# Performance work log

Measured on AMD Instinct MI355X. Metric: run time of the kernel, lower is better.

Reference implementation:

```python
"""Hybrid bidirectional encoder trunk, two layers, applied with shared weights to two request batches.

Inputs: x_prompt (BATCH, SEQ, D_MODEL), x_sample (DEC_BATCH, DEC_SEQ, D_MODEL), plus per-layer weights.
Outputs: (y_prompt (BATCH, SEQ, D_MODEL), y_sample (DEC_BATCH, DEC_SEQ, D_MODEL)).
Even layers: one combined input projection split into bidirectional gated linear attention (GLA, chunked,
low-rank decay gates, 4 heads) and FNet Fourier mixing (4 channel groups), concatenated into one output projection.
Odd layers: grouped-query softmax attention with QK RMS-norm and 2-D axial rotary positions, 128-query blocks.
Every layer is followed by a SwiGLU FFN; all sub-layers are pre-RMSNorm residual.
"""
import jax, jax.numpy as jnp
from jax import lax
import numpy as np

D_MODEL = 1024
BATCH = 8
SEQ = 4096
DEPTH = 2
DEC_BATCH = 8
DEC_SEQ = 2048

GRID_W = 64
NORM_EPS = 1e-6
GLA_HEADS = 4
GLA_DK = 64
GLA_DV = 128
GLA_RANK = 16
GLA_GATE_NORM = 16.0
GLA_CHUNK = 64
FNET_GROUPS = 4
FNET_GW = 128
ATTN_HEADS = 8
KV_HEADS = 2
HEAD_DIM = 128
ROPE_THETA = 10000.0
Q_BLOCK = 128
FFN_HIDDEN = -(-8 * D_MODEL // (3 * 256)) * 256
AB_IN = 2 * GLA_HEADS * GLA_DK + 2 * GLA_HEADS * GLA_DV + 2 * GLA_RANK + FNET_GROUPS * FNET_GW
AB_OUT = GLA_HEADS * GLA_DV + FNET_GROUPS * FNET_GW
C_IN = (ATTN_HEADS + 2 * KV_HEADS) * HEAD_DIM


def rms_norm(x, gain):
    xf = x.astype(jnp.float32)
    y = xf * lax.rsqrt(jnp.mean(xf * xf, axis=-1, keepdims=True) + NORM_EPS)
    return (y * gain.astype(jnp.float32)).astype(x.dtype)


def gla_direction(q, k, v, g):
    b_, s_, h_, dk = q.shape
    dv = v.shape[-1]
    n = s_ // GLA_CHUNK
    qc = q.reshape(b_, n, GLA_CHUNK, h_, dk)
    kc = k.reshape(b_, n, GLA_CHUNK, h_, dk)
    vc = v.reshape(b_, n, GLA_CHUNK, h_, dv)
    gc = g.reshape(b_, n, GLA_CHUNK, h_, dk)
    bcum = jnp.cumsum(gc, axis=2)
    q_in = qc * jnp.exp(bcum)
    k_in = kc * jnp.exp(-bcum)
    lower = jnp.tril(jnp.ones((GLA_CHUNK, GLA_CHUNK), dtype=bool))
    att = jnp.where(lower, jnp.einsum('bnihd,bnjhd->bnhij', q_in, k_in), 0.0)
    o_intra = jnp.einsum('bnhij,bnjhe->bnihe', att, vc)
    b_last = bcum[:, :, -1]
    d_state = jnp.einsum('bnjhd,bnjhe->bnhde', kc * jnp.exp(b_last[:, :, None] - bcum), vc)

    def step(state, inp):
        ds, dec = inp
        return dec[..., None] * state + ds, state

    init = jnp.zeros((b_, h_, dk, dv), jnp.float32)
    _, s_prev = lax.scan(step, init, (jnp.moveaxis(d_state, 1, 0), jnp.moveaxis(jnp.exp(b_last), 1, 0)))
    s_prev = jnp.moveaxis(s_prev, 0, 1)
    o_inter = jnp.einsum('bnihd,bnhde->bnihe', q_in, s_prev)
    return (o_intra + o_inter).reshape(b_, s_, h_, dv)


def ab_mixer(x, norm_g, w_in, up_f, bias_f, up_b, bias_b, out_g, w_out):
    b_, s_, _ = x.shape
    f32 = jnp.float32
    h = rms_norm(x, norm_g)
    sizes = [GLA_HEADS * GLA_DK, GLA_HEADS * GLA_DK, GLA_HEADS * GLA_DV, GLA_HEADS * GLA_DV, GLA_RANK, GLA_RANK]
    cuts = [int(c) for c in np.cumsum(sizes)]
    q, k, v, r, lf, lb, f = jnp.split(h @ w_in, cuts, axis=-1)
    q = q.astype(f32).reshape(b_, s_, GLA_HEADS, GLA_DK) * (GLA_DK ** -0.5)
    k = k.astype(f32).reshape(b_, s_, GLA_HEADS, GLA_DK)
    v = v.astype(f32).reshape(b_, s_, GLA_HEADS, GLA_DV)
    g_f = (jax.nn.log_sigmoid(lf.astype(f32) @ up_f.astype(f32) + bias_f.astype(f32)) / GLA_GATE_NORM).reshape(b_, s_, GLA_HEADS, GLA_DK)
    g_b = (jax.nn.log_sigmoid(lb.astype(f32) @ up_b.astype(f32) + bias_b.astype(f32)) / GLA_GATE_NORM).reshape(b_, s_, GLA_HEADS, GLA_DK)
    o_f = gla_direction(q, k, v, g_f)
    o_b = jnp.flip(gla_direction(jnp.flip(q, 1), jnp.flip(k, 1), jnp.flip(v, 1), jnp.flip(g_b, 1)), 1)
    o = rms_norm(o_f + o_b, out_g).reshape(b_, s_, GLA_HEADS * GLA_DV) * jax.nn.silu(r.astype(f32))
    fg = f.astype(f32).reshape(b_, s_, FNET_GROUPS, FNET_GW)
    fo = jnp.real(jnp.fft.fft2(fg, axes=(1, 3), norm='ortho')).reshape(b_, s_, FNET_GROUPS * FNET_GW)
    mixed = jnp.concatenate([o, fo], axis=-1).astype(x.dtype) @ w_out
    return x + mixed


def axial_angles(s_):
    rows = s_ // GRID_W
    row_idx = jnp.repeat(jnp.arange(rows), GRID_W).astype(jnp.float32)
    col_idx = jnp.tile(jnp.arange(GRID_W), rows).astype(jnp.float32)
    half = HEAD_DIM // 2
    inv = ROPE_THETA ** (-jnp.arange(0, half, 2, dtype=jnp.float32) / half)
    return row_idx[:, None] * inv[None, :], col_idx[:, None] * inv[None, :]


def rope_rotate(x, ang):
    m = ang.shape[-1]
    x1, x2 = x[..., :m], x[..., m:]
    c = jnp.cos(ang)[:, None, :]
    s = jnp.sin(ang)[:, None, :]
    return jnp.concatenate([x1 * c - x2 * s, x2 * c + x1 * s], axis=-1)


def apply_axial_rope(x, ang_row, ang_col):
    half = HEAD_DIM // 2
    xf = x.astype(jnp.float32)
    out = jnp.concatenate([rope_rotate(xf[..., :half], ang_row), rope_rotate(xf[..., half:], ang_col)], axis=-1)
    return out.astype(x.dtype)


def c_mixer(x, norm_g, w_in, qn_g, kn_g, w_out):
    b_, s_, _ = x.shape
    h = rms_norm(x, norm_g)
    q, k, v = jnp.split(h @ w_in, [ATTN_HEADS * HEAD_DIM, (ATTN_HEADS + KV_HEADS) * HEAD_DIM], axis=-1)
    q = rms_norm(q.reshape(b_, s_, ATTN_HEADS, HEAD_DIM), qn_g)
    k = rms_norm(k.reshape(b_, s_, KV_HEADS, HEAD_DIM), kn_g)
    v = v.reshape(b_, s_, KV_HEADS, HEAD_DIM)
    ang_row, ang_col = axial_angles(s_)
    q = apply_axial_rope(q, ang_row, ang_col)
    k = apply_axial_rope(k, ang_row, ang_col)
    group = ATTN_HEADS // KV_HEADS
    nblk = s_ // Q_BLOCK
    qb = jnp.moveaxis(q.reshape(b_, nblk, Q_BLOCK, KV_HEADS, group, HEAD_DIM), 1, 0)
    scale = HEAD_DIM ** -0.5

    def block(qblk):
        sc = jnp.einsum('bqkgd,bskd->bkgqs', qblk, k).astype(jnp.float32) * scale
        pr = jax.nn.softmax(sc, axis=-1).astype(v.dtype)
        return jnp.einsum('bkgqs,bskd->bqkgd', pr, v)

    o = lax.map(block, qb)
    o = jnp.moveaxis(o, 0, 1).reshape(b_, s_, ATTN_HEADS * HEAD_DIM)
    return x + o @ w_out


def swiglu_ffn(x, norm_g, w_gate, w_up, w_down):
    h = rms_norm(x, norm_g)
    return x + (jax.nn.silu(h @ w_gate) * (h @ w_up)) @ w_down


def trunk(x, ab_norm, ab_w_in, gla_up_f, gla_bias_f, gla_up_b, gla_bias_b, gla_out_norm, ab_w_out,
          c_norm, c_w_in, c_q_norm, c_k_norm, c_w_out, ffn_norm, ffn_w_gate, ffn_w_up, ffn_w_down):
    for i in range(DEPTH):
        j = i // 2
        if i % 2 == 0:
            x = ab_mixer(x, ab_norm[j], ab_w_in[j], gla_up_f[j], gla_bias_f[j], gla_up_b[j], gla_bias_b[j],
                         gla_out_norm[j], ab_w_out[j])
        else:
            x = c_mixer(x, c_norm[j], c_w_in[j], c_q_norm[j], c_k_norm[j], c_w_out[j])
        x = swiglu_ffn(x, ffn_norm[i], ffn_w_gate[i], ffn_w_up[i], ffn_w_down[i])
    return x


def setup_inputs(seed: int = 0) -> dict:
    key = jax.random.key(seed)
    ks = jax.random.split(key, 24)
    ne = (DEPTH + 1) // 2
    no = DEPTH // 2
    f32 = jnp.float32

    def nrm(k, shape, scale):
        return jax.random.normal(k, shape, f32) * scale

    def gain(k, shape):
        return 1.0 + 0.01 * jax.random.normal(k, shape, f32)

    return {
        'x_prompt': nrm(ks[0], (BATCH, SEQ, D_MODEL), 1.0),
        'x_sample': nrm(ks[1], (DEC_BATCH, DEC_SEQ, D_MODEL), 1.0),
        'ab_norm': gain(ks[2], (ne, D_MODEL)),
        'ab_w_in': nrm(ks[3], (ne, D_MODEL, AB_IN), D_MODEL ** -0.5),
        'gla_up_f': nrm(ks[4], (ne, GLA_RANK, GLA_HEADS * GLA_DK), GLA_RANK ** -0.5),
        'gla_bias_f': nrm(ks[5], (ne, GLA_HEADS * GLA_DK), 0.1),
        'gla_up_b': nrm(ks[6], (ne, GLA_RANK, GLA_HEADS * GLA_DK), GLA_RANK ** -0.5),
        'gla_bias_b': nrm(ks[7], (ne, GLA_HEADS * GLA_DK), 0.1),
        'gla_out_norm': gain(ks[8], (ne, GLA_DV)),
        'ab_w_out': nrm(ks[9], (ne, AB_OUT, D_MODEL), AB_OUT ** -0.5),
        'c_norm': gain(ks[10], (no, D_MODEL)),
        'c_w_in': nrm(ks[11], (no, D_MODEL, C_IN), D_MODEL ** -0.5),
        'c_q_norm': gain(ks[12], (no, HEAD_DIM)),
        'c_k_norm': gain(ks[13], (no, HEAD_DIM)),
        'c_w_out': nrm(ks[14], (no, ATTN_HEADS * HEAD_DIM, D_MODEL), (ATTN_HEADS * HEAD_DIM) ** -0.5),
        'ffn_norm': gain(ks[15], (DEPTH, D_MODEL)),
        'ffn_w_gate': nrm(ks[16], (DEPTH, D_MODEL, FFN_HIDDEN), D_MODEL ** -0.5),
        'ffn_w_up': nrm(ks[17], (DEPTH, D_MODEL, FFN_HIDDEN), D_MODEL ** -0.5),
        'ffn_w_down': nrm(ks[18], (DEPTH, FFN_HIDDEN, D_MODEL), FFN_HIDDEN ** -0.5),
    }


def reference(x_prompt, x_sample, ab_norm, ab_w_in, gla_up_f, gla_bias_f, gla_up_b, gla_bias_b, gla_out_norm,
              ab_w_out, c_norm, c_w_in, c_q_norm, c_k_norm, c_w_out, ffn_norm, ffn_w_gate, ffn_w_up, ffn_w_down):
    y_prompt = trunk(x_prompt, ab_norm, ab_w_in, gla_up_f, gla_bias_f, gla_up_b, gla_bias_b, gla_out_norm, ab_w_out,
                     c_norm, c_w_in, c_q_norm, c_k_norm, c_w_out, ffn_norm, ffn_w_gate, ffn_w_up, ffn_w_down)
    y_sample = trunk(x_sample, ab_norm, ab_w_in, gla_up_f, gla_bias_f, gla_up_b, gla_bias_b, gla_out_norm, ab_w_out,
                     c_norm, c_w_in, c_q_norm, c_k_norm, c_w_out, ffn_norm, ffn_w_gate, ffn_w_up, ffn_w_down)
    return (y_prompt, y_sample)
```

## Files before the change

kernel.hip:

```cpp
#include <hip/hip_runtime.h>
#include <hip/hip_cooperative_groups.h>
#include <cstdio>
#include <cstdint>
namespace cg = cooperative_groups;
#define DEVI __device__ __forceinline__
namespace pg8 {
#define PG8_LAS __attribute__((address_space(3)))
typedef unsigned short bf16_t;
typedef short bf16x8 __attribute__((ext_vector_type(8)));
typedef float f32x4 __attribute__((ext_vector_type(4)));
typedef unsigned u32x4 __attribute__((ext_vector_type(4)));
constexpr int BM = 256, BK = 64, HALF = 128, HTB = HALF * BK * 2  , STAGE_BYTES = 8 * HTB, NXCD = 8, WGM = 8;

__host__ __device__ __forceinline__ int lds_byte(int r, int c) { const int st = (r >> 4) * 2 + (c >> 5), rr = r & 15, cc = c & 31, ob = rr * 64 + cc * 2; return st * 1024 + (ob ^ (((ob >> 9) & 1) << 5)); }
__host__ __device__ __forceinline__ void stage_rc(int b, int& R, int& C) { const int st = b / 1024, sb = b % 1024, swz = sb ^ (((sb >> 9) & 1) << 5); R = (st >> 1) * 16 + swz / 64; C = (st & 1) * 32 + (swz % 64) / 2; }
__host__ __device__ __forceinline__ int perm32(int rho) { const int n = rho >> 4, i = rho & 15; return 8 * (i >> 2) + 4 * n + (i & 3); }

struct Unit { int pm, pn; };
struct Gemm { const bf16_t* A; const bf16_t* Bt; int M, N, K; };

struct StaticOrder {
    int nM, nN, nwg, G, c;
    __host__ __device__ void init(int M, int N, int G_, int c_) { nM = M / BM; nN = N / BM; nwg = nM * nN; G = G_; c = c_; }
    __host__ __device__ bool next(int i, Unit& u) const {
// ... 132 lines not shown
typedef short bf16x8 __attribute__((ext_vector_type(8)));
typedef float f32x4 __attribute__((ext_vector_type(4)));
typedef float f32x16 __attribute__((ext_vector_type(16)));
typedef unsigned u32x4 __attribute__((ext_vector_type(4)));
typedef unsigned u32x2 __attribute__((ext_vector_type(2)));
typedef float f32x2_t __attribute__((ext_vector_type(2)));
typedef __bf16 bf16x2_t __attribute__((ext_vector_type(2)));

constexpr int TP = 32768, TS = 16384, TT = TP + TS, DM = 1024, FFH = 2816, SP = 4096, SS = 2048;
constexpr float EPS = 1e-6f;
constexpr size_t MiB = 1u << 20;
constexpr size_t WS_CTL = 0, CTL_BYTES = 64 * 1024;
constexpr size_t WS_ROPE = 1 * MiB;
constexpr size_t WS_W_AB1 = 2 * MiB;
constexpr size_t WS_W_FT = 6 * MiB;
constexpr size_t WS_W_ABO = 8 * MiB;
constexpr size_t WS_W_GU0 = 10 * MiB;
constexpr size_t WS_W_D0 = 21 * MiB;
constexpr size_t WS_W_QKV = 27 * MiB;
constexpr size_t WS_W_CO = 30 * MiB;
constexpr size_t WS_W_GU1 = 32 * MiB;
constexpr size_t WS_W_D1 = 43 * MiB;
constexpr size_t WS_DEC = 49 * MiB;
constexpr size_t WS_C4 = 51 * MiB, WS_S4 = 67 * MiB;
constexpr size_t WS_C2 = 83 * MiB, WS_S2 = 87 * MiB;
constexpr size_t WS_PCP = 91 * MiB, WS_PSP = 107 * MiB;
constexpr size_t WS_PCS = 123 * MiB, WS_PSS = 131 * MiB;
constexpr size_t WS_SSQ = 1 * MiB + 256 * 1024;
constexpr size_t WS_XBA = 51 * MiB;
constexpr size_t WS_XBB = 147 * MiB;
constexpr size_t WS_H = WS_XBB;
constexpr size_t WS_BIG = 243 * MiB;
constexpr size_t WS_QKVR = WS_BIG;
constexpr size_t WS_G = WS_BIG + 144 * MiB;
constexpr size_t WS_FOLDF = WS_BIG;
constexpr size_t WS_FOLDG = WS_BIG + 4 * MiB;
constexpr size_t WS_ACT = WS_BIG;
constexpr size_t WS_Q = WS_BIG, WS_K = WS_BIG + 96 * MiB, WS_V = WS_BIG + 120 * MiB, WS_AO = WS_BIG + 144 * MiB;
constexpr size_t WS_END = WS_BIG + 264 * MiB;
constexpr size_t OUT_YTPC = 0, OUT_YTPS = 32 * MiB, OUT_YTSC = 64 * MiB, OUT_YTSS = 80 * MiB, OUT_DST = 96 * MiB;

DEVI float bf2f(bf16_t x) { return __uint_as_float(((unsigned)x) << 16); }
DEVI unsigned pk2(float lo, float hi) { f32x2_t v = {lo, hi}; bf16x2_t b = __builtin_convertvector(v, bf16x2_t); return __builtin_bit_cast(unsigned, b); }
DEVI bf16_t f2bf(float f) { return (bf16_t)(pk2(f, 0.f) & 0xffffu); }
DEVI u32x4 pk8(f32x4 a, f32x4 b) { u32x4 w; w.x = pk2(a[0], a[1]); w.y = pk2(a[2], a[3]); w.z = pk2(b[0], b[1]); w.w = pk2(b[2], b[3]); return w; }
DEVI float wave_sum(float v) {
#pragma unroll
    for (int o = 1; o < 64; o <<= 1) v += __shfl_xor(v, o);
    return v;
}
DEVI float logsig(float z) { return fminf(z, 0.f) - __logf(1.f + __expf(-fabsf(z))); }
DEVI float silu(float z) { return z * __builtin_amdgcn_rcpf(1.f + __expf(-z)); }

struct RotOrder { pg8::StaticOrder S;
    DEVI bool next(int i, pg8::Unit& u) const { if (!S.next(i, u)) return false; u.pn = (u.pn + ((u.pm >> 3) % 3)) & 7; return true; }
    DEVI void a_ready(const pg8::Unit&) const {}
    DEVI void done(const pg8::Unit&) const {} };
enum { EM_AB1, EM_AB1T, EM_FNETP, EM_FNETS, EM_RESIN, EM_RES, EM_GLU, EM_QKV };
template <int MODE, bool NEXT = false> struct Epi {
    static constexpr bool PERM = true, AFTER_DRAIN = false;
    bf16_t* O0; bf16_t* O1; bf16_t* O2; float* F0; const float* X0; const float* X1; const float* B0; const float* B1;
    const float* SQI; float* SQO; bf16_t* XBN; const float* GN;
    DEVI float rstd_of(int row) const { return rsqrtf(SQI[row] * (1.f / 1024.f) + EPS); }
    DEVI void operator()(const f32x4 (&acc)[2][2][4][2], const pg8::Unit& u, int wr, int wc, int fr, int fq) const {
        const int rbase = u.pm * 256 + wr * 64 + fr, cb = wc * 32 + 8 * fq;
        f32x4 ga[2][2];
        if constexpr (NEXT) {
#pragma unroll
            for (int bj = 0; bj < 2; ++bj) { ga[bj][0] = *(const f32x4*)(GN + u.pn * 256 + bj * 128 + cb); ga[bj][1] = *(const f32x4*)(GN + u.pn * 256 + bj * 128 + cb + 4); } }
        if constexpr (MODE == EM_AB1T) {
#pragma unroll
            for (int bj = 0; bj < 2; ++bj) { const f32x4 s0 = *(const f32x4*)(SQI + u.pn * 256 + bj * 128 + cb), s1 = *(const f32x4*)(SQI + u.pn * 256 + bj * 128 + cb + 4);
#pragma unroll
                for (int j = 0; j < 4; ++j) { ga[bj][0][j] = rsqrtf(s0[j] * (1.f / 1024.f) + EPS); ga[bj][1][j] = rsqrtf(s1[j] * (1.f / 1024.f) + EPS); } } }
        float rsv[2][4];
        if constexpr (MODE == EM_AB1 || MODE == EM_GLU || MODE == EM_QKV) {
#pragma unroll
            for (int ai = 0; ai < 2; ++ai)
#pragma unroll
                for (int m = 0; m < 4; ++m) rsv[ai][m] = SQI[rbase + ai * 128 + m * 16];
#pragma unroll
            for (int ai = 0; ai < 2; ++ai)
#pragma unroll
                for (int m = 0; m < 4; ++m) rsv[ai][m] = rsqrtf(rsv[ai][m] * (1.f / 1024.f) + EPS);
        }
#pragma unroll
        for (int ai = 0; ai < 2; ++ai)
#pragma unroll
            for (int m = 0; m < 4; ++m) {
                const int row = rbase + ai * 128 + m * 16;
                float rs = 1.f, ssq = 0.f;
                if constexpr (MODE == EM_AB1 || MODE == EM_GLU || MODE == EM_QKV) rs = rsv[ai][m];
                if constexpr (MODE == EM_GLU) {
                    const f32x4 g0 = acc[ai][0][m][0] * rs, g1 = acc[ai][0][m][1] * rs, u0 = acc[ai][1][m][0] * rs, u1 = acc[ai][1][m][1] * rs;
                    f32x4 a, b;
#pragma unroll
                    for (int j = 0; j < 4; ++j) { a[j] = silu(g0[j]) * u0[j]; b[j] = silu(g1[j]) * u1[j]; }
                    *(u32x4*)(O0 + (size_t)row * FFH + u.pn * 128 + cb) = pk8(a, b);
                } else {
#pragma unroll
                    for (int bj = 0; bj < 2; ++bj) {
                        f32x4 v0 = acc[ai][bj][m][0] * rs, v1 = acc[ai][bj][m][1] * rs;
                        const int c = bj * 128 + cb;
                        if constexpr (MODE == EM_AB1T) { v0 = v0 * ga[bj][0]; v1 = v1 * ga[bj][1]; }
                        if constexpr (MODE == EM_AB1) {
                            if (u.pn < 6) { *(u32x4*)(O0 + (size_t)row * 1536 + u.pn * 256 + c) = pk8(v0, v1); }
                            else { const int dir = u.pn - 6; const float* bias = dir ? B1 : B0;
                                const f32x4 b0 = *(const f32x4*)(bias + c), b1 = *(const f32x4*)(bias + c + 4);
                                f32x4 a, b;
#pragma unroll
                                for (int j = 0; j < 4; ++j) { a[j] = logsig(v0[j] + b0[j]) * 0.0625f; b[j] = logsig(v1[j] + b1[j]) * 0.0625f; }
                                float* gp = F0 + (size_t)row * 512 + dir * 256 + c; *(f32x4*)gp = a; *(f32x4*)(gp + 4) = b; }
                        } else if constexpr (MODE == EM_AB1T) {
                            const int cc = row, t0 = u.pn * 256;
                            bf16_t* dst;
                            if (t0 < TP) { const int b = t0 >> 12, s = (t0 & 4095) + c; dst = O0 + (size_t)(cc >> 9) * (4096 * 4096) + (size_t)(b * 512 + (cc & 511)) * 4096 + s; }
                            else { const int tt = t0 - TP, b = tt >> 11, s = (tt & 2047) + c; dst = O1 + (size_t)(cc >> 9) * (4096 * 2048) + (size_t)(b * 512 + (cc & 511)) * 2048 + s; }
                            *(u32x4*)dst = pk8(v0, v1);
                        } else if constexpr (MODE == EM_FNETP) {
                            *(u32x4*)(O0 + ((size_t)(u.pn >> 1) * 2048 + row) * 512 + (u.pn & 1) * 256 + c) = pk8(v0, v1);
                        } else if constexpr (MODE == EM_FNETS) {
                            *(u32x4*)(O0 + ((size_t)(u.pn >> 1) * 1024 + row) * 512 + (u.pn & 1) * 256 + c) = pk8(v0, v1);
                        } else if constexpr (MODE == EM_RESIN) {
                            const float* xp = (row < TP ? X0 + (size_t)row * 1024 : X1 + (size_t)(row - TP) * 1024) + u.pn * 256 + c;
                            float* op = F0 + (size_t)row * 1024 + u.pn * 256 + c;
                            const f32x4 x0 = *(const f32x4*)xp + v0, x1 = *(const f32x4*)(xp + 4) + v1;
                            *(f32x4*)op = x0; *(f32x4*)(op + 4) = x1;
                            if constexpr (NEXT) { ssq += (x0[0] * x0[0] + x0[1] * x0[1]) + (x0[2] * x0[2] + x0[3] * x0[3]) + (x1[0] * x1[0] + x1[1] * x1[1]) + (x1[2] * x1[2] + x1[3] * x1[3]);
                                *(u32x4*)(XBN + (size_t)row * 1024 + u.pn * 256 + c) = pk8(x0 * ga[bj][0], x1 * ga[bj][1]); }
                        } else if constexpr (MODE == EM_RES) {
                            float* op = F0 + (size_t)row * 1024 + u.pn * 256 + c;
                            const f32x4 x0 = *(const f32x4*)op + v0, x1 = *(const f32x4*)(op + 4) + v1;
                            *(f32x4*)op = x0; *(f32x4*)(op + 4) = x1;
                            if constexpr (NEXT) { ssq += (x0[0] * x0[0] + x0[1] * x0[1]) + (x0[2] * x0[2] + x0[3] * x0[3]) + (x1[0] * x1[0] + x1[1] * x1[1]) + (x1[2] * x1[2] + x1[3] * x1[3]);
                                *(u32x4*)(XBN + (size_t)row * 1024 + u.pn * 256 + c) = pk8(x0 * ga[bj][0], x1 * ga[bj][1]); }
                        } else if constexpr (MODE == EM_QKV) {
                            bf16_t* dst;
                            if (u.pn < 4) dst = O0 + (size_t)row * 1024 + u.pn * 256 + c;
                            else if (u.pn == 4) dst = O1 + (size_t)row * 256 + c;
                            else dst = O2 + (size_t)row * 256 + c;
// ... 10 lines not shown
    if (threadIdx.x < 128) tab[threadIdx.x] = cospif((float)threadIdx.x * (1.f / 64.f));
    __syncthreads();
    for (int it = gw; it < 1024 * 16; it += NGW) {
        const int k = it >> 4, cb = it & 15, cc = cb * 64 + lane, part = cc >> 9, g = (cc >> 7) & 3, l = cc & 127;
        const float* wr = win + (size_t)k * 2080 + 1568 + g * 128;
        const int sh = part ? 96 : 0;
        float acc = 0.f;
#pragma unroll 8
        for (int w = 0; w < 128; ++w) acc += wr[w] * tab[(w * l + sh) & 127];
        WFT[(size_t)cc * 1024 + k] = f2bf(acc);
    }
    for (int it = gw; it < 1024 * 8; it += NGW) {
        const int k = it >> 3, nb = it & 7, n = nb * 64 + lane, dir = n >> 8, nn = n & 255;
        const float* wr = win + (size_t)k * 2080 + 1536 + dir * 16;
        const float* up = dir ? upb : upf;
        float acc = 0.f;
#pragma unroll
        for (int r = 0; r < 16; ++r) acc += wr[r] * up[r * 256 + nn];
        WG[(size_t)n * 1024 + k] = f2bf(acc);
    }
    __syncthreads();
}
DEVI void p_dft(bf16_t* C, bf16_t* Sn, int S, int logS, int gt, int NGT) {
    const int lri = logS - 3;
    const long total = (long)(S / 2) << lri;
    const float nrm = rsqrtf((float)S * 128.f), xs = 2.f / (float)S;
    for (long it = gt; it < 2 * total; it += NGT) {
        const int part = it >= total; const long i2 = part ? it - total : it;
        const int k = (int)(i2 >> lri), s0 = (int)(i2 & ((1 << lri) - 1)) * 8;
        float v[8];
#pragma unroll
        for (int j = 0; j < 8; ++j) { const int idx = (k * (s0 + j)) & (S - 1); const float x = (float)idx * xs; v[j] = (part ? sinpif(x) : cospif(x)) * nrm; }
        u32x4 w; w.x = pk2(v[0], v[1]); w.y = pk2(v[2], v[3]); w.z = pk2(v[4], v[5]); w.w = pk2(v[6], v[7]);
        *(u32x4*)((part ? Sn : C) + (size_t)k * S + s0) = w;
    }
}
DEVI void p_fcombine(const bf16_t* PC, const bf16_t* PS, bf16_t* MIX, int tokbase, int S, int logSH, int gt, int NGT) {
    const int total = 8 << (logSH + 6);
    for (int it0 = gt; it0 < total; it0 += 4 * NGT) {
        u32x4 pc[4], ps[4];
#pragma unroll
        for (int u = 0; u < 4; ++u) { const int it = it0 + u * NGT, ch = it & 63, k = (it >> 6) & ((1 << logSH) - 1), b = it >> (6 + logSH);
            pc[u] = *(const u32x4*)(PC + ((size_t)(b << logSH) + k) * 512 + ch * 8); ps[u] = *(const u32x4*)(PS + ((size_t)(b << logSH) + k) * 512 + ch * 8); }
#pragma unroll
        for (int u = 0; u < 4; ++u) { const int it = it0 + u * NGT, ch = it & 63, k = (it >> 6) & ((1 << logSH) - 1), b = it >> (6 + logSH);
            u32x4 lo, hi;
#pragma unroll
            for (int j = 0; j < 4; ++j) { const float c0 = __uint_as_float(pc[u][j] << 16), c1 = __uint_as_float(pc[u][j] & 0xffff0000u), s0 = __uint_as_float(ps[u][j] << 16), s1 = __uint_as_float(ps[u][j] & 0xffff0000u);
                lo[j] = pk2(c0 - s0, c1 - s1); hi[j] = pk2(c0 + s0, c1 + s1); }
            *(u32x4*)(MIX + (size_t)(tokbase + b * S + k) * 1024 + 512 + ch * 8) = lo;
            if (k) *(u32x4*)(MIX + (size_t)(tokbase + b * S + S - k) * 1024 + 512 + ch * 8) = hi; }
    }
}
DEVI void p_fmid(const bf16_t* YC, bf16_t* MIX, int tokbase, int S, int gw, int NGW, int lane) {
    const float nrm = rsqrtf((float)S * 128.f);
    for (int r = gw; r < 4096; r += NGW) {
        const bf16_t* row = YC + (size_t)r * S; float acc = 0.f;
        for (int s0 = lane * 8; s0 < S; s0 += 512) { const u32x4 w = *(const u32x4*)(row + s0);
#pragma unroll
            for (int j = 0; j < 4; ++j) acc += __uint_as_float(w[j] << 16) - __uint_as_float(w[j] & 0xffff0000u); }
        acc = wave_sum(acc);
        if (lane == 0) MIX[(size_t)(tokbase + (r >> 9) * S + S / 2) * 1024 + 512 + (r & 511)] = f2bf(acc * nrm);
    }
}
DEVI void p_norm(const float* src0, const float* src1, const float* gain, bf16_t* H, float* SQ, int gw, int NGW, int lane) {
    f32x4 gv[4];
#pragma unroll
    for (int j = 0; j < 4; ++j) gv[j] = *((const f32x4*)gain + lane + 64 * j);
    for (int m = gw; m < TT; m += NGW) {
        const f32x4* xr = (const f32x4*)(m < TP ? src0 + (size_t)m * DM : src1 + (size_t)(m - TP) * DM) + lane;
        f32x4 v[4]; float s = 0.f;
#pragma unroll
        for (int j = 0; j < 4; ++j) { v[j] = xr[64 * j]; s += (v[j].x * v[j].x + v[j].y * v[j].y) + (v[j].z * v[j].z + v[j].w * v[j].w); }
        const float rstd = 1.f; { const float tot = wave_sum(s); if (lane == 0) SQ[m] = tot; }
        u32x2* o8 = (u32x2*)(H + (size_t)m * DM) + lane;
#pragma unroll
        for (int j = 0; j < 4; ++j) { u32x2 w; w.x = pk2(v[j].x * rstd * gv[j].x, v[j].y * rstd * gv[j].y); w.y = pk2(v[j].z * rstd * gv[j].z, v[j].w * rstd * gv[j].w); o8[64 * j] = w; }
    }
}
DEVI void tr_item(const float* W, int ld, int col0, bf16_t* WT, int Kd, int drow0, float scale, float* scr, int k0, int n0, int lane) {
#pragma unroll 8
    for (int i = 0; i < 32; ++i) { const int kk = 2 * i + (lane >> 5); scr[kk * 33 + (lane & 31)] = W[(size_t)(k0 + kk) * ld + col0 + n0 + (lane & 31)]; }
    asm volatile("s_waitcnt lgkmcnt(0)" ::: "memory");
    const int c = lane & 7;
#pragma unroll
// ... 455 lines not shown
    { PHASE_VARS
      if (PH(19)) { pg8::Gemm g{(const bf16_t*)(ws + WS_ACT), (const bf16_t*)(ws + (LAYER ? WS_W_D1 : WS_W_D0)), TT, 1024, FFH}; pg8::StaticOrder S; S.init(TT, 1024, G, bx);
        if constexpr (LAYER == 0) {
            Epi<EM_RES, true> E{nullptr, nullptr, nullptr, out, nullptr, nullptr, nullptr, nullptr, nullptr, SSQP(2), (bf16_t*)(ws + WS_XBB), ap->in[10]};
            pg8::gemm_phase<Epi<EM_RES, true>, pg8::StaticOrder, true, true>(lds3, g, S, E);
        } else {
            Epi<EM_RES> E{nullptr, nullptr, nullptr, out, nullptr, nullptr, nullptr, nullptr, nullptr, nullptr, nullptr, nullptr};
            pg8::gemm_phase<Epi<EM_RES>, pg8::StaticOrder, true, true>(lds3, g, S, E); } } }
}

__global__ void __launch_bounds__(512, 2) mega_fwd(Args a_unused) {
    extern __shared__ __attribute__((aligned(16))) unsigned char lds[];
    LAS3 unsigned char* lds3 = (LAS3 unsigned char*)lds;
    { if (threadIdx.x < 32) ((LAS3 unsigned*)(lds3 + MISC_OFF))[threadIdx.x] = 0u;
      __syncthreads();
      CArgsP ap0 = (CArgsP)__builtin_amdgcn_kernarg_segment_ptr();
      (void)xcd_barrier_post((unsigned*)(ap0->ws + WS_CTL) + CW_BAR, (volatile LAS3 unsigned*)(lds3 + MISC_OFF)); }
    { PHASE_VARS
      REP(0) if (PH(0)) p_fold(ap->in[3], ap->in[4], ap->in[6], (bf16_t*)(ws + WS_W_FT), (bf16_t*)(ws + WS_W_AB1) + (size_t)1536 * 1024, (float*)lds, gw, NGW, lane);
      REP(0) if (PH(1)) { p_dft((bf16_t*)(ws + WS_C4), (bf16_t*)(ws + WS_S4), 4096, 12, gt, NGT); p_dft((bf16_t*)(ws + WS_C2), (bf16_t*)(ws + WS_S2), 2048, 11, gt, NGT); }
      if (gt < 2048) { const int idx = gt >> 5, i = gt & 31; const float inv = powf(10000.f, -(float)(2 * i) * (1.f / 64.f)); const float ang = (float)idx * inv;
          ((float2*)(ws + WS_ROPE))[gt] = make_float2((float)cos((double)ang), (float)sin((double)ang)); }
      for (int i = gt; i < 3 * TT; i += NGT) SSQP(1)[i] = 0.f;
      REP(0) if (PH(2)) p_norm(ap->in[0], ap->in[1], ap->in[2], (bf16_t*)(ws + WS_XBB), SSQP(0), gw, NGW, lane); }
    __syncthreads();
    { PHASE_VARS
      REP(3) if (PH(3)) { float* scr = (float*)(lds + wave * 16384);
      const float* win = ap->in[3];
      for (int it = gw; it < 11008; it += NGW) { int r = it;
          if (tr_mat<0>(r, win, 2080, 0, 1024, 256, (bf16_t*)(ws + WS_W_AB1), 0, 0.125f, scr, lane)) continue;
          if (tr_mat<0>(r, win, 2080, 256, 1024, 1280, (bf16_t*)(ws + WS_W_AB1), 256, 1.f, scr, lane)) continue;
          if (tr_mat<0>(r, ap->in[9], 1024, 0, 1024, 1024, (bf16_t*)(ws + WS_W_ABO), 0, 1.f, scr, lane)) continue;
          if (tr_mat<1>(r, ap->in[16], FFH, 0, 1024, FFH, (bf16_t*)(ws + WS_W_GU0), 0, 1.f, scr, lane)) continue;
          if (tr_mat<2>(r, ap->in[17], FFH, 0, 1024, FFH, (bf16_t*)(ws + WS_W_GU0), 0, 1.f, scr, lane)) continue;
          if (tr_mat<0>(r, ap->in[18], 1024, 0, FFH, 1024, (bf16_t*)(ws + WS_W_D0), 0, 1.f, scr, lane)) continue;
          if (tr_mat<0>(r, ap->in[11], 1536, 0, 1024, 1536, (bf16_t*)(ws + WS_W_QKV), 0, 1.f, scr, lane)) continue;
          if (tr_mat<0>(r, ap->in[14], 1024, 0, 1024, 1024, (bf16_t*)(ws + WS_W_CO), 0, 1.f, scr, lane)) continue;
          if (tr_mat<1>(r, ap->in[16] + (size_t)1024 * FFH, FFH, 0, 1024, FFH, (bf16_t*)(ws + WS_W_GU1), 0, 1.f, scr, lane)) continue;
          if (tr_mat<2>(r, ap->in[17] + (size_t)1024 * FFH, FFH, 0, 1024, FFH, (bf16_t*)(ws + WS_W_GU1), 0, 1.f, scr, lane)) continue;
          if (tr_mat<0>(r, ap->in[18] + (size_t)1024 * FFH, 1024, 0, FFH, 1024, (bf16_t*)(ws + WS_W_D1), 0, 1.f, scr, lane)) continue;
      } } }
    GRID_SYNC_CG();
    { PHASE_VARS
      REP(4) if (PH(4)) { pg8::Gemm g{(const bf16_t*)(ws + WS_XBB), (const bf16_t*)(ws + WS_W_AB1), TT, 2048, 1024}; RotOrder S; S.S.init(TT, 2048, G, bx);
        Epi<EM_AB1> E{(bf16_t*)(ws + WS_QKVR), nullptr, nullptr, (float*)(ws + WS_G), nullptr, nullptr, ap->in[5], ap->in[7], SSQP(0), nullptr, nullptr, nullptr};
        pg8::gemm_phase<Epi<EM_AB1>, RotOrder, true, true>(lds3, g, S, E); } }
    { PHASE_VARS
      REP(5) if (PH(5)) { pg8::Gemm g{(const bf16_t*)(ws + WS_W_FT), (const bf16_t*)(ws + WS_XBB), 1024, TT, 1024}; pg8::StaticOrder S; S.init(1024, TT, G, bx);
        Epi<EM_AB1T> E{(bf16_t*)((unsigned char*)out + OUT_YTPC), (bf16_t*)((unsigned char*)out + OUT_YTSC), nullptr, nullptr, nullptr, nullptr, nullptr, nullptr, SSQP(0), nullptr, nullptr, nullptr};
        pg8::gemm_phase<Epi<EM_AB1T>, pg8::StaticOrder, true, true>(lds3, g, S, E); } }
    GRID_SYNC();
    { PHASE_VARS
      REP(6) if (PH(6)) { pg8::Gemm g{(const bf16_t*)(ws + WS_C4), (const bf16_t*)((unsigned char*)out + OUT_YTPC), 2048, 4096, 4096}; pg8::StaticOrder S; S.init(2048, 4096, G, bx);
        Epi<EM_FNETP> E{(bf16_t*)(ws + WS_PCP), nullptr, nullptr, nullptr, nullptr, nullptr, nullptr, nullptr, nullptr, nullptr, nullptr, nullptr};
        pg8::gemm_phase<Epi<EM_FNETP>, pg8::StaticOrder, true, true>(lds3, g, S, E); } }
    { PHASE_VARS
      REP(6) if (PH(6)) { pg8::Gemm g{(const bf16_t*)(ws + WS_S4), (const bf16_t*)((unsigned char*)out + OUT_YTPS), 2048, 4096, 4096}; pg8::StaticOrder S; S.init(2048, 4096, G, (bx + G / 2) % G);
        Epi<EM_FNETP> E{(bf16_t*)(ws + WS_PSP), nullptr, nullptr, nullptr, nullptr, nullptr, nullptr, nullptr, nullptr, nullptr, nullptr, nullptr};
        pg8::gemm_phase<Epi<EM_FNETP>, pg8::StaticOrder, true, true>(lds3, g, S, E); } }
    { PHASE_VARS
      REP(6) if (PH(7)) { pg8::Gemm g{(const bf16_t*)(ws + WS_C2), (const bf16_t*)((unsigned char*)out + OUT_YTSC), 1024, 4096, 2048}; pg8::StaticOrder S; S.init(1024, 4096, G, (bx + G / 2) % G);
        Epi<EM_FNETS> E{(bf16_t*)(ws + WS_PCS), nullptr, nullptr, nullptr, nullptr, nullptr, nullptr, nullptr, nullptr, nullptr, nullptr, nullptr};
        pg8::gemm_phase<Epi<EM_FNETS>, pg8::StaticOrder, true, true>(lds3, g, S, E); } }
    { PHASE_VARS
      REP(6) if (PH(7)) { pg8::Gemm g{(const bf16_t*)(ws + WS_S2), (const bf16_t*)((unsigned char*)out + OUT_YTSS), 1024, 4096, 2048}; pg8::StaticOrder S; S.init(1024, 4096, G, (bx + G / 4) % G);
        Epi<EM_FNETS> E{(bf16_t*)(ws + WS_PSS), nullptr, nullptr, nullptr, nullptr, nullptr, nullptr, nullptr, nullptr, nullptr, nullptr, nullptr};
        pg8::gemm_phase<Epi<EM_FNETS>, pg8::StaticOrder, true, true>(lds3, g, S, E); } }
    { PHASE_VARS
      REP(8) if (PH(8)) { const int half = G / 2;
        const bf16_t* QKVR = (const bf16_t*)(ws + WS_QKVR); const float* Gb = (const float*)(ws + WS_G); bf16_t* DST = (bf16_t*)((unsigned char*)out + OUT_DST); float* DEC = (float*)(ws + WS_DEC);
        const int first = bx < half ? bx : 2048 + bx - half, last = bx < half ? 2048 : 3072;
        GlaLd A; gla_load<false>(A, first, QKVR, Gb, DST, tid);
        for (int item = first; item < last; item += half) { GlaLd B; const int nx = item + half < last ? item + half : item;
            gla_load<false>(B, nx, QKVR, Gb, DST, tid);
            gla_a_item(A, item, DST, DEC, lds, tid, wave, lane); A = B; } } }
    GRID_SYNC();
    { PHASE_VARS
      if (PH(9)) for (int g2 = gt; g2 < 131072; g2 += NGT) p_scan((bf16_t*)((unsigned char*)out + OUT_DST), (const float*)(ws + WS_DEC), g2);
      p_fcombine((const bf16_t*)(ws + WS_PCP), (const bf16_t*)(ws + WS_PSP), H, 0, 4096, 11, gt, NGT);
      p_fcombine((const bf16_t*)(ws + WS_PCS), (const bf16_t*)(ws + WS_PSS), H, TP, 2048, 10, gt, NGT);
      p_fmid((const bf16_t*)((unsigned char*)out + OUT_YTPC), H, 0, 4096, gw, NGW, lane);
      p_fmid((const bf16_t*)((unsigned char*)out + OUT_YTSC), H, TP, 2048, gw, NGW, lane); }
    GRID_SYNC();
    { PHASE_VARS
      REP(10) if (PH(10)) { const bf16_t* QKVR = (const bf16_t*)(ws + WS_QKVR); const float* Gb = (const float*)(ws + WS_G); const bf16_t* DST = (const bf16_t*)((unsigned char*)out + OUT_DST);
        GlaLd A; gla_load<true>(A, bx, QKVR, Gb, DST, tid);
        for (int item = bx; item < 3072; item += G) { GlaLd B; const int nx = item + G < 3072 ? item + G : item;
            gla_load<true>(B, nx, QKVR, Gb, DST, tid);
            gla_c_item(A, item, QKVR, DST, ap->in[8], H, lds, tid, wave, lane); A = B; } } }
    GRID_SYNC();
    { PHASE_VARS
      if (PH(11)) { pg8::Gemm g{H, (const bf16_t*)(ws + WS_W_ABO), TT, 1024, 1024}; pg8::StaticOrder S; S.init(TT, 1024, G, bx);
        Epi<EM_RESIN, true> E{nullptr, nullptr, nullptr, out, ap->in[0], ap->in[1], nullptr, nullptr, nullptr, SSQP(1), (bf16_t*)(ws + WS_XBA), ap->in[15]};
        pg8::gemm_phase<Epi<EM_RESIN, true>, pg8::StaticOrder, true, true>(lds3, g, S, E); } }
    GRID_SYNC();
    ffn_block<0>(lds3);
    GRID_SYNC();
    { PHASE_VARS
      if (PH(13)) { pg8::Gemm g{(const bf16_t*)(ws + WS_XBB), (const bf16_t*)(ws + WS_W_QKV), TT, 1536, 1024}; pg8::StaticOrder S; S.init(TT, 1536, G, bx);
        Epi<EM_QKV> E{(bf16_t*)(ws + WS_Q), (bf16_t*)(ws + WS_K), (bf16_t*)(ws + WS_V), nullptr, nullptr, nullptr, nullptr, nullptr, SSQP(2), nullptr, nullptr, nullptr};
        pg8::gemm_phase<Epi<EM_QKV>, pg8::StaticOrder, true, true>(lds3, g, S, E); } }
    GRID_SYNC();
    { PHASE_VARS
      if (PH(14)) p_qkrope((bf16_t*)(ws + WS_Q), (bf16_t*)(ws + WS_K), ap->in[12], ap->in[13], (const float2*)(ws + WS_ROPE), gw, NGW, lane); }
    GRID_SYNC();
// ... 42 lines not shown
```

Measured before the change: 3.917 ms.

## Fold FNet DFT input by real-signal symmetry to halve DFT GEMM work

Exploits DFT symmetry: the pre-norm pass now builds sum and difference rows of token pairs (j, S-j), so the cosine and sine DFT GEMMs run over half the sequence length with half-size twiddle matrices. The middle token (j=S/2) is handled by a small separate dot-product pass (p_ymid), and its result is folded back into the combine and mid steps with an alternating sign. The fold transpose GEMM uses a new FoldOrder and drops the per-column rstd scaling, since that scaling is now applied during the fold. The GLA work split is also rebalanced to make room for the extra p_ymid work. This cuts GEMM FLOPs and traffic, but adds a more complex prep pass, new workspace regions and more places where bf16 rounding happens.

```diff
diff --git a/kernel.hip b/kernel.hip
--- a/kernel.hip
+++ b/kernel.hip
@@ -178,8 +178,10 @@
 constexpr size_t WS_W_GU1 = 32 * MiB;
 constexpr size_t WS_W_D1 = 43 * MiB;
 constexpr size_t WS_DEC = 49 * MiB;
-constexpr size_t WS_C4 = 51 * MiB, WS_S4 = 67 * MiB;
-constexpr size_t WS_C2 = 83 * MiB, WS_S2 = 87 * MiB;
+constexpr size_t WS_C4 = 51 * MiB, WS_S4 = 59 * MiB;
+constexpr size_t WS_C2 = 67 * MiB, WS_S2 = 69 * MiB;
+constexpr size_t WS_HM = 1 * MiB + 64 * 1024;
+constexpr size_t WS_YMID = 1 * MiB + 128 * 1024;
 constexpr size_t WS_PCP = 91 * MiB, WS_PSP = 107 * MiB;
 constexpr size_t WS_PCS = 123 * MiB, WS_PSS = 131 * MiB;
 constexpr size_t WS_SSQ = 1 * MiB + 256 * 1024;
@@ -194,7 +196,8 @@
 constexpr size_t WS_ACT = WS_BIG;
 constexpr size_t WS_Q = WS_BIG, WS_K = WS_BIG + 96 * MiB, WS_V = WS_BIG + 120 * MiB, WS_AO = WS_BIG + 144 * MiB;
 constexpr size_t WS_END = WS_BIG + 264 * MiB;
-constexpr size_t OUT_YTPC = 0, OUT_YTPS = 32 * MiB, OUT_YTSC = 64 * MiB, OUT_YTSS = 80 * MiB, OUT_DST = 96 * MiB;
+constexpr size_t OUT_YTPC = 0, OUT_YTPS = 16 * MiB, OUT_YTSC = 32 * MiB, OUT_YTSS = 40 * MiB, OUT_HS = 96 * MiB, OUT_HD = 144 * MiB, OUT_DST = 96 * MiB;
+constexpr int TF = 24576, TFP = 16384;
 
 DEVI float bf2f(bf16_t x) { return __uint_as_float(((unsigned)x) << 16); }
 DEVI unsigned pk2(float lo, float hi) { f32x2_t v = {lo, hi}; bf16x2_t b = __builtin_convertvector(v, bf16x2_t); return __builtin_bit_cast(unsigned, b); }
@@ -210,6 +213,10 @@
 
 struct RotOrder { pg8::StaticOrder S;
     DEVI bool next(int i, pg8::Unit& u) const { if (!S.next(i, u)) return false; u.pn = (u.pn + ((u.pm >> 3) % 3)) & 7; return true; }
+    DEVI void a_ready(const pg8::Unit&) const {}
+    DEVI void done(const pg8::Unit&) const {} };
+struct FoldOrder { int G, c;
+    DEVI bool next(int i, pg8::Unit& u) const { const int L = i * G + c; if (L >= 384) return false; u.pm = L & 3; u.pn = (L >> 2) + (u.pm >> 1) * 96; return true; }
     DEVI void a_ready(const pg8::Unit&) const {}
     DEVI void done(const pg8::Unit&) const {} };
 enum { EM_AB1, EM_AB1T, EM_FNETP, EM_FNETS, EM_RESIN, EM_RES, EM_GLU, EM_QKV };
@@ -224,11 +231,6 @@
         if constexpr (NEXT) {
 #pragma unroll
             for (int bj = 0; bj < 2; ++bj) { ga[bj][0] = *(const f32x4*)(GN + u.pn * 256 + bj * 128 + cb); ga[bj][1] = *(const f32x4*)(GN + u.pn * 256 + bj * 128 + cb + 4); } }
-        if constexpr (MODE == EM_AB1T) {
-#pragma unroll
-            for (int bj = 0; bj < 2; ++bj) { const f32x4 s0 = *(const f32x4*)(SQI + u.pn * 256 + bj * 128 + cb), s1 = *(const f32x4*)(SQI + u.pn * 256 + bj * 128 + cb + 4);
-#pragma unroll
-                for (int j = 0; j < 4; ++j) { ga[bj][0][j] = rsqrtf(s0[j] * (1.f / 1024.f) + EPS); ga[bj][1][j] = rsqrtf(s1[j] * (1.f / 1024.f) + EPS); } } }
         float rsv[2][4];
         if constexpr (MODE == EM_AB1 || MODE == EM_GLU || MODE == EM_QKV) {
 #pragma unroll
@@ -258,7 +260,6 @@
                     for (int bj = 0; bj < 2; ++bj) {
                         f32x4 v0 = acc[ai][bj][m][0] * rs, v1 = acc[ai][bj][m][1] * rs;
                         const int c = bj * 128 + cb;
-                        if constexpr (MODE == EM_AB1T) { v0 = v0 * ga[bj][0]; v1 = v1 * ga[bj][1]; }
                         if constexpr (MODE == EM_AB1) {
                             if (u.pn < 6) { *(u32x4*)(O0 + (size_t)row * 1536 + u.pn * 256 + c) = pk8(v0, v1); }
                             else { const int dir = u.pn - 6; const float* bias = dir ? B1 : B0;
@@ -268,10 +269,10 @@
                                 for (int j = 0; j < 4; ++j) { a[j] = logsig(v0[j] + b0[j]) * 0.0625f; b[j] = logsig(v1[j] + b1[j]) * 0.0625f; }
                                 float* gp = F0 + (size_t)row * 512 + dir * 256 + c; *(f32x4*)gp = a; *(f32x4*)(gp + 4) = b; }
                         } else if constexpr (MODE == EM_AB1T) {
-                            const int cc = row, t0 = u.pn * 256;
+                            const int cc = row, part = cc >> 9, t0 = (u.pn - 96 * part) * 256;
                             bf16_t* dst;
-                            if (t0 < TP) { const int b = t0 >> 12, s = (t0 & 4095) + c; dst = O0 + (size_t)(cc >> 9) * (4096 * 4096) + (size_t)(b * 512 + (cc & 511)) * 4096 + s; }
-                            else { const int tt = t0 - TP, b = tt >> 11, s = (tt & 2047) + c; dst = O1 + (size_t)(cc >> 9) * (4096 * 2048) + (size_t)(b * 512 + (cc & 511)) * 2048 + s; }
+                            if (t0 < TFP) { const int b = t0 >> 11, s = (t0 & 2047) + c; dst = O0 + (size_t)part * (4096 * 2048) + (size_t)(b * 512 + (cc & 511)) * 2048 + s; }
+                            else { const int tt = t0 - TFP, b = tt >> 10, s = (tt & 1023) + c; dst = O1 + (size_t)part * (4096 * 1024) + (size_t)(b * 512 + (cc & 511)) * 1024 + s; }
                             *(u32x4*)dst = pk8(v0, v1);
                         } else if constexpr (MODE == EM_FNETP) {
                             *(u32x4*)(O0 + ((size_t)(u.pn >> 1) * 2048 + row) * 512 + (u.pn & 1) * 256 + c) = pk8(v0, v1);
@@ -328,7 +329,7 @@
     __syncthreads();
 }
 DEVI void p_dft(bf16_t* C, bf16_t* Sn, int S, int logS, int gt, int NGT) {
-    const int lri = logS - 3;
+    const int lri = logS - 4;
     const long total = (long)(S / 2) << lri;
     const float nrm = rsqrtf((float)S * 128.f), xs = 2.f / (float)S;
     for (long it = gt; it < 2 * total; it += NGT) {
@@ -338,10 +339,11 @@
 #pragma unroll
         for (int j = 0; j < 8; ++j) { const int idx = (k * (s0 + j)) & (S - 1); const float x = (float)idx * xs; v[j] = (part ? sinpif(x) : cospif(x)) * nrm; }
         u32x4 w; w.x = pk2(v[0], v[1]); w.y = pk2(v[2], v[3]); w.z = pk2(v[4], v[5]); w.w = pk2(v[6], v[7]);
-        *(u32x4*)((part ? Sn : C) + (size_t)k * S + s0) = w;
-    }
-}
-DEVI void p_fcombine(const bf16_t* PC, const bf16_t* PS, bf16_t* MIX, int tokbase, int S, int logSH, int gt, int NGT) {
+        *(u32x4*)((part ? Sn : C) + (size_t)k * (S / 2) + s0) = w;
+    }
+}
+DEVI void p_fcombine(const bf16_t* PC, const bf16_t* PS, const float* YM, bf16_t* MIX, int tokbase, int S, int logSH, int gt, int NGT) {
+    const float nrm = rsqrtf((float)S * 128.f);
     const int total = 8 << (logSH + 6);
     for (int it0 = gt; it0 < total; it0 += 4 * NGT) {
         u32x4 pc[4], ps[4];
@@ -350,23 +352,68 @@
             pc[u] = *(const u32x4*)(PC + ((size_t)(b << logSH) + k) * 512 + ch * 8); ps[u] = *(const u32x4*)(PS + ((size_t)(b << logSH) + k) * 512 + ch * 8); }
 #pragma unroll
         for (int u = 0; u < 4; ++u) { const int it = it0 + u * NGT, ch = it & 63, k = (it >> 6) & ((1 << logSH) - 1), b = it >> (6 + logSH);
-            u32x4 lo, hi;
+            u32x4 lo, hi; const float sg = (k & 1) ? -nrm : nrm;
+            const f32x4 m0 = *(const f32x4*)(YM + b * 512 + ch * 8), m1 = *(const f32x4*)(YM + b * 512 + ch * 8 + 4);
 #pragma unroll
             for (int j = 0; j < 4; ++j) { const float c0 = __uint_as_float(pc[u][j] << 16), c1 = __uint_as_float(pc[u][j] & 0xffff0000u), s0 = __uint_as_float(ps[u][j] << 16), s1 = __uint_as_float(ps[u][j] & 0xffff0000u);
-                lo[j] = pk2(c0 - s0, c1 - s1); hi[j] = pk2(c0 + s0, c1 + s1); }
+                const float e0 = sg * (j < 2 ? m0[2 * j] : m1[2 * j - 4]), e1 = sg * (j < 2 ? m0[2 * j + 1] : m1[2 * j - 3]);
+                lo[j] = pk2(c0 - s0 + e0, c1 - s1 + e1); hi[j] = pk2(c0 + s0 + e0, c1 + s1 + e1); }
             *(u32x4*)(MIX + (size_t)(tokbase + b * S + k) * 1024 + 512 + ch * 8) = lo;
             if (k) *(u32x4*)(MIX + (size_t)(tokbase + b * S + S - k) * 1024 + 512 + ch * 8) = hi; }
     }
 }
-DEVI void p_fmid(const bf16_t* YC, bf16_t* MIX, int tokbase, int S, int gw, int NGW, int lane) {
-    const float nrm = rsqrtf((float)S * 128.f);
+DEVI void p_fmid(const bf16_t* YC, const float* YM, bf16_t* MIX, int tokbase, int S, int gw, int NGW, int lane) {
+    const float nrm = rsqrtf((float)S * 128.f); const int SH = S / 2;
     for (int r = gw; r < 4096; r += NGW) {
-        const bf16_t* row = YC + (size_t)r * S; float acc = 0.f;
-        for (int s0 = lane * 8; s0 < S; s0 += 512) { const u32x4 w = *(const u32x4*)(row + s0);
+        const bf16_t* row = YC + (size_t)r * SH; float acc = 0.f;
+        for (int s0 = lane * 8; s0 < SH; s0 += 512) { const u32x4 w = *(const u32x4*)(row + s0);
 #pragma unroll
             for (int j = 0; j < 4; ++j) acc += __uint_as_float(w[j] << 16) - __uint_as_float(w[j] & 0xffff0000u); }
         acc = wave_sum(acc);
-        if (lane == 0) MIX[(size_t)(tokbase + (r >> 9) * S + S / 2) * 1024 + 512 + (r & 511)] = f2bf(acc * nrm);
+        if (lane == 0) MIX[(size_t)(tokbase + (r >> 9) * S + SH) * 1024 + 512 + (r & 511)] = f2bf((acc + YM[r]) * nrm);
+    }
+}
+DEVI void p_ymid(const bf16_t* HM, const bf16_t* WFT, float* YM, int gw, int NGW, int lane) {
+    for (int it = gw; it < 16 * 512; it += NGW) { const int q = it >> 9, c = it & 511;
+        const u32x4 a0 = *(const u32x4*)(HM + q * 1024 + lane * 16), a1 = *(const u32x4*)(HM + q * 1024 + lane * 16 + 8);
+        const u32x4 w0 = *(const u32x4*)(WFT + (size_t)c * 1024 + lane * 16), w1 = *(const u32x4*)(WFT + (size_t)c * 1024 + lane * 16 + 8);
+        float acc = 0.f;
+#pragma unroll
+        for (int j = 0; j < 4; ++j) { acc += __uint_as_float(a0[j] << 16) * __uint_as_float(w0[j] << 16) + __uint_as_float(a0[j] & 0xffff0000u) * __uint_as_float(w0[j] & 0xffff0000u);
+            acc += __uint_as_float(a1[j] << 16) * __uint_as_float(w1[j] << 16) + __uint_as_float(a1[j] & 0xffff0000u) * __uint_as_float(w1[j] & 0xffff0000u); }
+        acc = wave_sum(acc);
+        if (lane == 0) YM[it] = acc;
+    }
+}
+DEVI void p_prep_fold(const float* x_p, const float* x_s, const float* gain, bf16_t* XB, float* SQ, bf16_t* HS, bf16_t* HD, bf16_t* HM, int gw, int NGW, int lane) {
+    f32x4 gv[4];
+#pragma unroll
+    for (int j = 0; j < 4; ++j) gv[j] = *((const f32x4*)gain + lane + 64 * j);
+    for (int it = gw; it < 8 * 2049 + 8 * 1025; it += NGW) {
+        int q, j, S, tb, tfb;
+        if (it < 8 * 2049) { q = it / 2049; j = it - q * 2049; S = 4096; tb = q * 4096; tfb = q * 2048; }
+        else { const int i2 = it - 8 * 2049; q = i2 / 1025; j = i2 - q * 1025; S = 2048; tb = TP + q * 2048; tfb = TFP + q * 1024; q += 8; }
+        const bool pair = j > 0 && j < S / 2;
+        const int ra = tb + j, rb = pair ? tb + S - j : ra;
+        const f32x4* xa = (const f32x4*)(ra < TP ? x_p + (size_t)ra * DM : x_s + (size_t)(ra - TP) * DM) + lane;
+        const f32x4* xb = (const f32x4*)(rb < TP ? x_p + (size_t)rb * DM : x_s + (size_t)(rb - TP) * DM) + lane;
+        f32x4 va[4], vb[4]; float sa = 0.f, sb = 0.f;
+#pragma unroll
+        for (int t = 0; t < 4; ++t) { va[t] = xa[64 * t]; vb[t] = xb[64 * t]; }
+#pragma unroll
+        for (int t = 0; t < 4; ++t) { sa += (va[t].x * va[t].x + va[t].y * va[t].y) + (va[t].z * va[t].z + va[t].w * va[t].w); sb += (vb[t].x * vb[t].x + vb[t].y * vb[t].y) + (vb[t].z * vb[t].z + vb[t].w * vb[t].w); }
+        sa = wave_sum(sa); sb = wave_sum(sb);
+        const float rsa = rsqrtf(sa * (1.f / DM) + EPS), rsb = pair ? rsqrtf(sb * (1.f / DM) + EPS) : 0.f;
+        if (lane == 0) { SQ[ra] = sa; if (pair) SQ[rb] = sb; }
+        u32x2* oa = (u32x2*)(XB + (size_t)ra * DM) + lane; u32x2* ob = (u32x2*)(XB + (size_t)rb * DM) + lane;
+        u32x2* os = (u32x2*)((j == S / 2 ? HM + (size_t)q * DM : HS + (size_t)(tfb + j) * DM)) + lane; u32x2* od = (u32x2*)(HD + (size_t)(tfb + (j == S / 2 ? 0 : j)) * DM) + lane;
+#pragma unroll
+        for (int t = 0; t < 4; ++t) { const f32x4 ga = va[t] * gv[t], gb = vb[t] * gv[t];
+            u32x2 w; w.x = pk2(ga.x, ga.y); w.y = pk2(ga.z, ga.w); oa[64 * t] = w;
+            if (pair) { w.x = pk2(gb.x, gb.y); w.y = pk2(gb.z, gb.w); ob[64 * t] = w; }
+            const f32x4 ha = ga * rsa, hb = gb * rsb;
+            w.x = pk2(ha.x + hb.x, ha.y + hb.y); w.y = pk2(ha.z + hb.z, ha.w + hb.w); os[64 * t] = w;
+            if (j != S / 2) { w.x = pk2(ha.x - hb.x, ha.y - hb.y); w.y = pk2(ha.z - hb.z, ha.w - hb.w); od[64 * t] = w; } }
     }
 }
 DEVI void p_norm(const float* src0, const float* src1, const float* gain, bf16_t* H, float* SQ, int gw, int NGW, int lane) {
@@ -868,7 +915,7 @@
       if (gt < 2048) { const int idx = gt >> 5, i = gt & 31; const float inv = powf(10000.f, -(float)(2 * i) * (1.f / 64.f)); const float ang = (float)idx * inv;
           ((float2*)(ws + WS_ROPE))[gt] = make_float2((float)cos((double)ang), (float)sin((double)ang)); }
       for (int i = gt; i < 3 * TT; i += NGT) SSQP(1)[i] = 0.f;
-      REP(0) if (PH(2)) p_norm(ap->in[0], ap->in[1], ap->in[2], (bf16_t*)(ws + WS_XBB), SSQP(0), gw, NGW, lane); }
+      REP(0) if (PH(2)) p_prep_fold(ap->in[0], ap->in[1], ap->in[2], (bf16_t*)(ws + WS_XBB), SSQP(0), (bf16_t*)((unsigned char*)out + OUT_HS), (bf16_t*)((unsigned char*)out + OUT_HD), (bf16_t*)(ws + WS_HM), gw, NGW, lane); }
     __syncthreads();
     { PHASE_VARS
       REP(3) if (PH(3)) { float* scr = (float*)(lds + wave * 16384);
@@ -892,41 +939,42 @@
         Epi<EM_AB1> E{(bf16_t*)(ws + WS_QKVR), nullptr, nullptr, (float*)(ws + WS_G), nullptr, nullptr, ap->in[5], ap->in[7], SSQP(0), nullptr, nullptr, nullptr};
         pg8::gemm_phase<Epi<EM_AB1>, RotOrder, true, true>(lds3, g, S, E); } }
     { PHASE_VARS
-      REP(5) if (PH(5)) { pg8::Gemm g{(const bf16_t*)(ws + WS_W_FT), (const bf16_t*)(ws + WS_XBB), 1024, TT, 1024}; pg8::StaticOrder S; S.init(1024, TT, G, bx);
-        Epi<EM_AB1T> E{(bf16_t*)((unsigned char*)out + OUT_YTPC), (bf16_t*)((unsigned char*)out + OUT_YTSC), nullptr, nullptr, nullptr, nullptr, nullptr, nullptr, SSQP(0), nullptr, nullptr, nullptr};
-        pg8::gemm_phase<Epi<EM_AB1T>, pg8::StaticOrder, true, true>(lds3, g, S, E); } }
+      REP(5) if (PH(5)) { pg8::Gemm g{(const bf16_t*)(ws + WS_W_FT), (const bf16_t*)((unsigned char*)out + OUT_HS), 1024, 2 * TF, 1024}; FoldOrder S{G, (bx + G / 2) % G};
+        Epi<EM_AB1T> E{(bf16_t*)((unsigned char*)out + OUT_YTPC), (bf16_t*)((unsigned char*)out + OUT_YTSC), nullptr, nullptr, nullptr, nullptr, nullptr, nullptr, nullptr, nullptr, nullptr, nullptr};
+        pg8::gemm_phase<Epi<EM_AB1T>, FoldOrder, true, true>(lds3, g, S, E); } }
     GRID_SYNC();
     { PHASE_VARS
-      REP(6) if (PH(6)) { pg8::Gemm g{(const bf16_t*)(ws + WS_C4), (const bf16_t*)((unsigned char*)out + OUT_YTPC), 2048, 4096, 4096}; pg8::StaticOrder S; S.init(2048, 4096, G, bx);
+      REP(6) if (PH(6)) { pg8::Gemm g{(const bf16_t*)(ws + WS_C4), (const bf16_t*)((unsigned char*)out + OUT_YTPC), 2048, 4096, 2048}; pg8::StaticOrder S; S.init(2048, 4096, G, bx);
         Epi<EM_FNETP> E{(bf16_t*)(ws + WS_PCP), nullptr, nullptr, nullptr, nullptr, nullptr, nullptr, nullptr, nullptr, nullptr, nullptr, nullptr};
         pg8::gemm_phase<Epi<EM_FNETP>, pg8::StaticOrder, true, true>(lds3, g, S, E); } }
     { PHASE_VARS
-      REP(6) if (PH(6)) { pg8::Gemm g{(const bf16_t*)(ws + WS_S4), (const bf16_t*)((unsigned char*)out + OUT_YTPS), 2048, 4096, 4096}; pg8::StaticOrder S; S.init(2048, 4096, G, (bx + G / 2) % G);
+      REP(6) if (PH(6)) { pg8::Gemm g{(const bf16_t*)(ws + WS_S4), (const bf16_t*)((unsigned char*)out + OUT_YTPS), 2048, 4096, 2048}; pg8::StaticOrder S; S.init(2048, 4096, G, (bx + G / 2) % G);
         Epi<EM_FNETP> E{(bf16_t*)(ws + WS_PSP), nullptr, nullptr, nullptr, nullptr, nullptr, nullptr, nullptr, nullptr, nullptr, nullptr, nullptr};
         pg8::gemm_phase<Epi<EM_FNETP>, pg8::StaticOrder, true, true>(lds3, g, S, E); } }
     { PHASE_VARS
-      REP(6) if (PH(7)) { pg8::Gemm g{(const bf16_t*)(ws + WS_C2), (const bf16_t*)((unsigned char*)out + OUT_YTSC), 1024, 4096, 2048}; pg8::StaticOrder S; S.init(1024, 4096, G, (bx + G / 2) % G);
+      REP(6) if (PH(7)) { pg8::Gemm g{(const bf16_t*)(ws + WS_C2), (const bf16_t*)((unsigned char*)out + OUT_YTSC), 1024, 4096, 1024}; pg8::StaticOrder S; S.init(1024, 4096, G, (bx + G / 2) % G);
         Epi<EM_FNETS> E{(bf16_t*)(ws + WS_PCS), nullptr, nullptr, nullptr, nullptr, nullptr, nullptr, nullptr, nullptr, nullptr, nullptr, nullptr};
         pg8::gemm_phase<Epi<EM_FNETS>, pg8::StaticOrder, true, true>(lds3, g, S, E); } }
     { PHASE_VARS
-      REP(6) if (PH(7)) { pg8::Gemm g{(const bf16_t*)(ws + WS_S2), (const bf16_t*)((unsigned char*)out + OUT_YTSS), 1024, 4096, 2048}; pg8::StaticOrder S; S.init(1024, 4096, G, (bx + G / 4) % G);
+      REP(6) if (PH(7)) { pg8::Gemm g{(const bf16_t*)(ws + WS_S2), (const bf16_t*)((unsigned char*)out + OUT_YTSS), 1024, 4096, 1024}; pg8::StaticOrder S; S.init(1024, 4096, G, (bx + G / 4) % G);
         Epi<EM_FNETS> E{(bf16_t*)(ws + WS_PSS), nullptr, nullptr, nullptr, nullptr, nullptr, nullptr, nullptr, nullptr, nullptr, nullptr, nullptr};
         pg8::gemm_phase<Epi<EM_FNETS>, pg8::StaticOrder, true, true>(lds3, g, S, E); } }
     { PHASE_VARS
       REP(8) if (PH(8)) { const int half = G / 2;
         const bf16_t* QKVR = (const bf16_t*)(ws + WS_QKVR); const float* Gb = (const float*)(ws + WS_G); bf16_t* DST = (bf16_t*)((unsigned char*)out + OUT_DST); float* DEC = (float*)(ws + WS_DEC);
-        const int first = bx < half ? bx : 2048 + bx - half, last = bx < half ? 2048 : 3072;
+        const int first = bx < half ? bx : 1920 + bx - half, last = bx < half ? 1920 : 3072;
         GlaLd A; gla_load<false>(A, first, QKVR, Gb, DST, tid);
         for (int item = first; item < last; item += half) { GlaLd B; const int nx = item + half < last ? item + half : item;
             gla_load<false>(B, nx, QKVR, Gb, DST, tid);
-            gla_a_item(A, item, DST, DEC, lds, tid, wave, lane); A = B; } } }
+            gla_a_item(A, item, DST, DEC, lds, tid, wave, lane); A = B; } }
+      p_ymid((const bf16_t*)(ws + WS_HM), (const bf16_t*)(ws + WS_W_FT), (float*)(ws + WS_YMID), gw, NGW, lane); }
     GRID_SYNC();
     { PHASE_VARS
       if (PH(9)) for (int g2 = gt; g2 < 131072; g2 += NGT) p_scan((bf16_t*)((unsigned char*)out + OUT_DST), (const float*)(ws + WS_DEC), g2);
-      p_fcombine((const bf16_t*)(ws + WS_PCP), (const bf16_t*)(ws + WS_PSP), H, 0, 4096, 11, gt, NGT);
-      p_fcombine((const bf16_t*)(ws + WS_PCS), (const bf16_t*)(ws + WS_PSS), H, TP, 2048, 10, gt, NGT);
-      p_fmid((const bf16_t*)((unsigned char*)out + OUT_YTPC), H, 0, 4096, gw, NGW, lane);
-      p_fmid((const bf16_t*)((unsigned char*)out + OUT_YTSC), H, TP, 2048, gw, NGW, lane); }
+      p_fcombine((const bf16_t*)(ws + WS_PCP), (const bf16_t*)(ws + WS_PSP), (const float*)(ws + WS_YMID), H, 0, 4096, 11, gt, NGT);
+      p_fcombine((const bf16_t*)(ws + WS_PCS), (const bf16_t*)(ws + WS_PSS), (const float*)(ws + WS_YMID) + 8 * 512, H, TP, 2048, 10, gt, NGT);
+      p_fmid((const bf16_t*)((unsigned char*)out + OUT_YTPC), (const float*)(ws + WS_YMID), H, 0, 4096, gw, NGW, lane);
+      p_fmid((const bf16_t*)((unsigned char*)out + OUT_YTSC), (const float*)(ws + WS_YMID) + 8 * 512, H, TP, 2048, gw, NGW, lane); }
     GRID_SYNC();
     { PHASE_VARS
       REP(10) if (PH(10)) { const bf16_t* QKVR = (const bf16_t*)(ws + WS_QKVR); const float* Gb = (const float*)(ws + WS_G); const bf16_t* DST = (const bf16_t*)((unsigned char*)out + OUT_DST);
```

Measured after the change: 3.818 ms. 1.03x faster.
